# Kernel tuning notes

Measured on AMD Instinct MI355X. Metric: run time of the kernel, lower is better.

Reference implementation:

```python
import math
import jax
import jax.numpy as jnp
from jax import lax
import numpy as np

D_MODEL = 1024
BATCH = 8
SEQ = 2048
DEPTH = 4

GRID_W = 64
CTX_LEN = 256
N_EVEN = (DEPTH + 1) // 2
N_ODD = DEPTH // 2

HGRN_HEADS = 4
HGRN_HEAD_DIM = 128
HGRN_WIDTH = HGRN_HEADS * HGRN_HEAD_DIM

MLA_HEADS = 8
MLA_Q_RANK = 384
MLA_KV_RANK = 256
MLA_NOPE = 64
MLA_ROPE = 32
MLA_V = 64

RET_HEADS = 4
RET_QK = 64
RET_V = 128

DIFF_HEADS = 4
DIFF_QK = 64
DIFF_V = 128

FFN_HIDDEN = -(-8 * D_MODEL // (3 * 256)) * 256

EVEN_SIZES = (HGRN_WIDTH,) * 5 + (MLA_Q_RANK, MLA_KV_RANK, MLA_ROPE)
ODD_SIZES = (RET_HEADS * RET_QK, RET_HEADS * RET_QK, RET_HEADS * RET_V, RET_HEADS * RET_V,
             DIFF_HEADS * 2 * DIFF_QK, DIFF_HEADS * 2 * DIFF_QK, DIFF_HEADS * DIFF_V)
EVEN_IN = sum(EVEN_SIZES)
ODD_IN = sum(ODD_SIZES)
MIX_WIDTH = HGRN_WIDTH + MLA_HEADS * MLA_V

CHUNK = 64
Q_BLOCK = 128
ROPE_BASE = 10000.0
EPS = 1e-6


def rms_norm(x, g=None):
    xf = x.astype(jnp.float32)
    y = xf * lax.rsqrt(jnp.mean(xf * xf, axis=-1, keepdims=True) + EPS)
    if g is not None:
        y = y * g.astype(jnp.float32)
    return y.astype(x.dtype)


def split_cols(a, sizes):
    idx = [int(i) for i in np.cumsum(sizes)[:-1]]
    return jnp.split(a, idx, axis=-1)


def rope_1d(x, pos):
    half = x.shape[-1] // 2
    inv = ROPE_BASE ** (-jnp.arange(half, dtype=jnp.float32) / half)
    ang = pos.astype(jnp.float32)[:, None] * inv[None, :]
    shape = (1, x.shape[1]) + (1,) * (x.ndim - 3) + (half,)
    cos = jnp.cos(ang).reshape(shape).astype(x.dtype)
    sin = jnp.sin(ang).reshape(shape).astype(x.dtype)
    x1, x2 = x[..., :half], x[..., half:]
    return jnp.concatenate([x1 * cos - x2 * sin, x1 * sin + x2 * cos], axis=-1)


def rope_2d(x):
    n = x.shape[1]
    rows = n // GRID_W
    row = jnp.repeat(jnp.arange(rows), GRID_W)
    col = jnp.arange(rows * GRID_W) % GRID_W
    half = x.shape[-1] // 2
    return jnp.concatenate([rope_1d(x[..., :half], row), rope_1d(x[..., half:], col)], axis=-1)


def attend(q, k, v, scale):
    s = jnp.einsum('bqhd,bkhd->bhqk', q, k).astype(jnp.float32) * scale
    p = jax.nn.softmax(s, axis=-1).astype(v.dtype)
    return jnp.einsum('bhqk,bkhv->bqhv', p, v)


def diff_attend(q, k, v, scale, lam):
    s = jnp.einsum('bqhmd,bkhmd->bhmqk', q, k).astype(jnp.float32) * scale
    p = jax.nn.softmax(s, axis=-1)
    a = (p[:, :, 0] - lam * p[:, :, 1]).astype(v.dtype)
    return jnp.einsum('bhqk,bkhv->bqhv', a, v)


def sweep_query_blocks(fn, q):
    b, n = q.shape[:2]
    nb = n // Q_BLOCK
    qb = jnp.moveaxis(q.reshape((b, nb, Q_BLOCK) + q.shape[2:]), 1, 0)
    out = lax.map(fn, qb)
    return jnp.moveaxis(out, 0, 1).reshape((b, n) + out.shape[3:])


def gla_scan(q, k, v, log_f, s0):
    b, n, h, _ = q.shape
    dv = v.shape[-1]
    nc = n // CHUNK

    def chunks(a):
        return a.astype(jnp.float32).reshape(b, nc, CHUNK, h, a.shape[-1]).transpose(1, 0, 3, 2, 4)

    causal = jnp.tril(jnp.ones((CHUNK, CHUNK), dtype=bool))[:, :, None]

    def step(S, inp):
        qc, kc, vc, gc = inp
        bcum = jnp.cumsum(gc, axis=2)
        diff = bcum[:, :, :, None, :] - bcum[:, :, None, :, :]
        dec = jnp.where(causal, jnp.exp(jnp.where(causal, diff, 0.0)), 0.0)
        att = jnp.einsum('bhtd,bhsd,bhtsd->bhts', qc, kc, dec)
        o = (jnp.einsum('bhts,bhsv->bhtv', att, vc)
             + jnp.einsum('bhtd,bhdv->bhtv', qc * jnp.exp(bcum), S))
        b_last = bcum[:, :, -1:, :]
        S = (jnp.exp(b_last[:, :, 0, :, None]) * S
             + jnp.einsum('bhsd,bhsv->bhdv', kc * jnp.exp(b_last - bcum), vc))
        return S, o

    S, o = lax.scan(step, s0, (chunks(q), chunks(k), chunks(v), chunks(log_f)))
    o = o.transpose(1, 0, 3, 2, 4).reshape(b, n, h, dv)
    return o.astype(v.dtype), S


def retention_scan(q, k, v, log_gamma, s0):
    b, n, h, _ = q.shape
    dv = v.shape[-1]
    nc = n // CHUNK
    lg = log_gamma.astype(jnp.float32)
    t = jnp.arange(CHUNK, dtype=jnp.float32)
    rel = t[:, None] - t[None, :]
    dmat = jnp.where(rel >= 0, jnp.exp(jnp.maximum(rel, 0.0)[None] * lg[:, None, None]), 0.0)
    q_dec = jnp.exp((t + 1.0)[None, :] * lg[:, None])
    k_dec = jnp.exp((CHUNK - 1.0 - t)[None, :] * lg[:, None])
    c_dec = jnp.exp(CHUNK * lg)

    def chunks(a):
        return a.astype(jnp.float32).reshape(b, nc, CHUNK, h, a.shape[-1]).transpose(1, 0, 3, 2, 4)

    def step(S, inp):
        qc, kc, vc = inp
        att = jnp.einsum('bhtd,bhsd->bhts', qc, kc) * dmat
        o = (jnp.einsum('bhts,bhsv->bhtv', att, vc)
             + jnp.einsum('bhtd,bhdv->bhtv', qc * q_dec[:, :, None], S))
        S = c_dec[:, None, None] * S + jnp.einsum('bhsd,bhsv->bhdv', kc * k_dec[:, :, None], vc)
        return S, o

    S, o = lax.scan(step, s0, (chunks(q), chunks(k), chunks(v)))
    o = o.transpose(1, 0, 3, 2, 4).reshape(b, n, h, dv)
    return o.astype(v.dtype), S


def run_prefix_scan(scan_fn, ctx_seqs, lat_seqs, extra, s0, reverse):
    flip = (lambda a: jnp.flip(a, axis=1)) if reverse else (lambda a: a)
    o_ctx, s_ctx = scan_fn(*[flip(a) for a in ctx_seqs], *extra, s0)
    o_lat, _ = scan_fn(*[flip(a) for a in lat_seqs], *extra, s_ctx)
    return flip(o_ctx), flip(o_lat)


def hgrn2_group(z_lat, z_ctx, lb, norm_g, need_ctx):
    scale = HGRN_HEAD_DIM ** -0.5

    def heads(a):
        return a.reshape(a.shape[:2] + (HGRN_HEADS, HGRN_HEAD_DIM))

    def seqs(z, d):
        q, i, f_fwd, f_bwd, _ = z
        zf = (f_fwd, f_bwd)[d].astype(jnp.float32)
        lb_d = lb[d]
        k = (1.0 - lb_d) * jax.nn.sigmoid(-zf)
        log_f = jax.nn.log_sigmoid(zf) + jnp.log1p(lb_d * jnp.exp(-zf))
        return (heads(q) * scale, heads(k), heads(i), heads(log_f))

    b = z_lat[0].shape[0]
    s0 = jnp.zeros((b, HGRN_HEADS, HGRN_HEAD_DIM, HGRN_HEAD_DIM), jnp.float32)
    fwd = run_prefix_scan(gla_scan, seqs(z_ctx, 0), seqs(z_lat, 0), (), s0, False)
    bwd = run_prefix_scan(gla_scan, seqs(z_ctx, 1), seqs(z_lat, 1), (), s0, True)

    def readout(o, g):
        return (rms_norm(o, norm_g) * jax.nn.silu(heads(g))).reshape(g.shape)

    out_lat = readout(fwd[1] + bwd[1], z_lat[4])
    out_ctx = readout(fwd[0] + bwd[0], z_ctx[4]) if need_ctx else None
    return out_lat, out_ctx


def mla_group(p_lat, p_ctx, q_norm_g, w_uq, kv_norm_g, w_ukv, need_ctx):
    scale = (MLA_NOPE + MLA_ROPE) ** -0.5

    def qkv(p, rotate):
        c_q, c_kv, k_rope = p
        b, n = c_q.shape[:2]
        q = (rms_norm(c_q, q_norm_g) @ w_uq).reshape(b, n, MLA_HEADS, MLA_NOPE + MLA_ROPE)
        kv = (rms_norm(c_kv, kv_norm_g) @ w_ukv).reshape(b, n, MLA_HEADS, MLA_NOPE + MLA_V)
        q_nope, q_rope = q[..., :MLA_NOPE], q[..., MLA_NOPE:]
        k_nope, v = kv[..., :MLA_NOPE], kv[..., MLA_NOPE:]
        k_rope = k_rope[:, :, None, :]
        if rotate:
            q_rope, k_rope = rope_2d(q_rope), rope_2d(k_rope)
        q = jnp.concatenate([q_nope, q_rope], axis=-1)
        k = jnp.concatenate([k_nope, jnp.broadcast_to(k_rope, (b, n, MLA_HEADS, MLA_ROPE))], axis=-1)
        return q, k, v

    q_l, k_l, v_l = qkv(p_lat, True)
    q_c, k_c, v_c = qkv(p_ctx, False)
    k_all = jnp.concatenate([k_c, k_l], axis=1)
    v_all = jnp.concatenate([v_c, v_l], axis=1)
    o_lat = sweep_query_blocks(lambda qb: attend(qb, k_all, v_all, scale), q_l)
    out_lat = o_lat.reshape(o_lat.shape[:2] + (MLA_HEADS * MLA_V,))
    out_ctx = None
    if need_ctx:
        o_ctx = attend(q_c, k_c, v_c, scale)
        out_ctx = o_ctx.reshape(o_ctx.shape[:2] + (MLA_HEADS * MLA_V,))
    return out_lat, out_ctx


def retention_group(p_lat, p_ctx, decay_logits, need_ctx):
    log_gamma = jax.nn.log_sigmoid(decay_logits.astype(jnp.float32))

    def qkv(p, rotate):
        q, k, v, _ = p
        b, n = q.shape[:2]
        q = q.reshape(b, n, RET_HEADS, RET_QK)
        k = k.reshape(b, n, RET_HEADS, RET_QK) * (RET_QK ** -0.5)
        v = v.reshape(b, n, RET_HEADS, RET_V)
        if rotate:
            pos = jnp.arange(n)
            q, k = rope_1d(q, pos), rope_1d(k, pos)
        return q, k, v

    lat = qkv(p_lat, True)
    ctx = qkv(p_ctx, False)
    b = p_lat[0].shape[0]
    s0 = jnp.zeros((b, RET_HEADS, RET_QK, RET_V), jnp.float32)
    fwd = run_prefix_scan(retention_scan, ctx, lat, (log_gamma[0],), s0, False)
    bwd = run_prefix_scan(retention_scan, ctx, lat, (log_gamma[1],), s0, True)

    def readout(o, g):
        gh = g.reshape(g.shape[:2] + (RET_HEADS, RET_V))
        return (rms_norm(o) * jax.nn.silu(gh)).reshape(g.shape)

    out_lat = readout(fwd[1] + bwd[1], p_lat[3])
    out_ctx = readout(fwd[0] + bwd[0], p_ctx[3]) if need_ctx else None
    return out_lat, out_ctx


def diff_group(p_lat, p_ctx, lam_params, subln_g, layer_idx, need_ctx):
    scale = DIFF_QK ** -0.5
    lambda_init = 0.8 - 0.6 * math.exp(-0.3 * layer_idx)
    lp = lam_params.astype(jnp.float32)
    lam = jnp.exp(jnp.sum(lp[0] * lp[1])) - jnp.exp(jnp.sum(lp[2] * lp[3])) + lambda_init

    def qkv(p, rotate):
        q, k, v = p
        b, n = q.shape[:2]
        q = q.reshape(b, n, DIFF_HEADS, 2, DIFF_QK)
        k = k.reshape(b, n, DIFF_HEADS, 2, DIFF_QK)
        v = v.reshape(b, n, DIFF_HEADS, DIFF_V)
        if rotate:
            q, k = rope_2d(q), rope_2d(k)
        return q, k, v
# ... rest of the reference not shown
```

## Files before the change

### kernel.hip

```cpp
#include <hip/hip_runtime.h>
#include <hip/hip_cooperative_groups.h>
#include <cstdio>
#include <cstdint>
namespace cg = cooperative_groups;
#define otid() ({ int t_ = (int)threadIdx.x; asm volatile("" : "+v"(t_)); t_; })
extern __shared__ __attribute__((aligned(16))) unsigned char g_lds_dyn[];
#define ptid() (*(volatile __attribute__((address_space(3))) int*)((__attribute__((address_space(3))) unsigned char*)g_lds_dyn + 131072 + 1024 + 4 * (int)threadIdx.x))
namespace pg8 {
#define PG8_LAS __attribute__((address_space(3)))
typedef unsigned short bf16_t;
typedef short bf16x8 __attribute__((ext_vector_type(8)));
typedef float f32x4 __attribute__((ext_vector_type(4)));
typedef unsigned u32x4 __attribute__((ext_vector_type(4)));
constexpr int BM = 256, BK = 64, HALF = 128, HTB = HALF * BK * 2  , STAGE_BYTES = 8 * HTB, NXCD = 8, WGM = 8;

__host__ __device__ __forceinline__ int lds_byte(int r, int c) { const int st = (r >> 4) * 2 + (c >> 5), rr = r & 15, cc = c & 31, ob = rr * 64 + cc * 2; return st * 1024 + (ob ^ (((ob >> 9) & 1) << 5)); }
__host__ __device__ __forceinline__ void stage_rc(int b, int& R, int& C) { const int st = b / 1024, sb = b % 1024, swz = sb ^ (((sb >> 9) & 1) << 5); R = (st >> 1) * 16 + swz / 64; C = (st & 1) * 32 + (swz % 64) / 2; }
__host__ __device__ __forceinline__ int perm32(int rho) { const int n = rho >> 4, i = rho & 15; return 8 * (i >> 2) + 4 * n + (i & 3); }

struct Unit { int pm, pn; };
struct Gemm { const bf16_t* A; const bf16_t* Bt; int M, N, K; };

struct StaticOrder {
    int nM, nN, nwg, G, c;
// ... 162 lines not shown
            PG8_WAIT_V(6); PG8_BAR; PG8_MMA(1, 1, At, B1); PG8_BAR;
            PG8_LDB(B0, 1, 0); PG8_SCHED; PG8_LDA(At, 1, 0); PG8_STAGE(PG8_SA(0, 1), a2 + hstep, voffA);
            PG8_WAIT_L(8); PG8_BAR; PG8_WAIT_L(0); PG8_MMA(0, 0, At, B0); PG8_BAR; PG8_SCHED;
            PG8_LDB(B1, 1, 1); PG8_STAGE(PG8_SB(1, 0), b3, voffB);
            PG8_BAR; PG8_WAIT_L(0); PG8_MMA(0, 1, At, B1); PG8_BAR;
            PG8_LDA(At, 1, 1); PG8_STAGE(PG8_SA(1, 0), a3, voffA);
            PG8_BAR; PG8_WAIT_L(0); PG8_MMA(1, 0, At, B0); PG8_BAR; PG8_SCHED;
            PG8_STAGE(PG8_SB(1, 1), b3 + hstep, voffB);
            PG8_WAIT_V(6); PG8_BAR; PG8_MMA(1, 1, At, B1); PG8_BAR;
            }
        }
        if constexpr (ALIGN_EPI) { if (wr == 0) PG8_BAR; }
        if constexpr (!Epi::AFTER_DRAIN) { E(acc, cur, wr, wc, fr, fq); S.done(cur); }
        if (!has_next) break;
#pragma unroll
        for (int a = 0; a < 2; ++a)
#pragma unroll
            for (int b = 0; b < 2; ++b)
#pragma unroll
                for (int m = 0; m < 4; ++m)
#pragma unroll
                    for (int n = 0; n < 2; ++n) acc[a][b][m][n] = (f32x4){0.f, 0.f, 0.f, 0.f};
        cur = nxt; cA = nA; cB = nB; ++ui;
        if constexpr (ALIGN_EPI) { if (wr == 1) PG8_BAR; }
    }
    PG8_WAIT_V(0);
    if constexpr (!ALIGN_EPI) { if (wr == 0) PG8_BAR; }
    PG8_BAR;
    if constexpr (Epi::AFTER_DRAIN) { E.fused(acc, cur, wr, wc, fr, fq, lds, wid, lane); S.done(cur); }
#undef PG8_SA
#undef PG8_SB
#undef PG8_STAGE
#undef PG8_LDA
#undef PG8_LDB
#undef PG8_MMA
#undef PG8_WAIT_V
#undef PG8_WAIT_L
#undef PG8_BAR
#undef PG8_SCHED
}
}

typedef unsigned short bf16;
typedef short bf16x8 __attribute__((ext_vector_type(8)));
typedef short s16x4 __attribute__((ext_vector_type(4)));
typedef float f32x4 __attribute__((ext_vector_type(4)));
typedef float f32x16 __attribute__((ext_vector_type(16)));
typedef unsigned u32x4 __attribute__((ext_vector_type(4)));
typedef unsigned u32x2 __attribute__((ext_vector_type(2)));
#define LAS __attribute__((address_space(3)))

constexpr int NB = 8, TPB = 2304, MT = NB * TPB, DM = 1024, NLAT = 2048;
constexpr int NP_E = 3328, NP_O = 3072, FF = 2816;
constexpr float EPSN = 1e-6f;
constexpr size_t MiB = 1u << 20;
constexpr size_t WS_CTL = 0, WS_MOD = 1 * MiB, WS_X = 2 * MiB, WS_H = 74 * MiB, WS_MIX = 110 * MiB, WS_P = 146 * MiB, WS_W = 263 * MiB,
                 WS_OSC = 290 * MiB, WS_KR = 326 * MiB, WS_END = 328 * MiB;
constexpr size_t WS_CQN = WS_MIX, WS_CKVN = WS_MIX + 14 * MiB, WS_DSCR = WS_H;
constexpr size_t W_IN = 0, W_OUT = 13 * MiB / 2, W_GU = 17 * MiB / 2, W_DN = 39 * MiB / 2, W_UQ = 25 * MiB, W_UKV = 25 * MiB + 768 * 1024;
constexpr size_t OUT_KV = 0, OUT_Q = 36 * MiB;
constexpr int LDS_MAIN = 131072, LDS_BYTES = LDS_MAIN + 1024 + 2048;

struct Args { const float* in[23]; float* out; unsigned char* ws; int lo, hi; };
typedef __attribute__((address_space(4))) const Args* KArgP;
__device__ __forceinline__ KArgP kargs() { KArgP p = (KArgP)__builtin_amdgcn_kernarg_segment_ptr(); asm volatile("" : "+s"(p)); return p; }

__device__ __forceinline__ float bf2f(unsigned short h) { return __uint_as_float((unsigned)h << 16); }
__device__ __forceinline__ unsigned f2bf(float f) { unsigned u = __float_as_uint(f); return (u + 0x7fffu + ((u >> 16) & 1u)) >> 16; }
__device__ __forceinline__ unsigned pk2(float lo, float hi) { return f2bf(lo) | (f2bf(hi) << 16); }
__device__ __forceinline__ float wave_sum(float v) {
#pragma unroll
    for (int o = 1; o < 64; o <<= 1) v += __shfl_xor(v, o);
    return v;
}
__device__ __forceinline__ float silu_f(float g) { return g / (1.0f + __expf(-g)); }
__device__ __forceinline__ void sincos_r(float ang, float& s, float& c) {
    float r = ang * 0.15915494309189535f; r = r - __builtin_floorf(r);
    s = __builtin_amdgcn_sinf(r); c = __builtin_amdgcn_cosf(r);
}
__device__ __forceinline__ float inv_freq(int i, int half) { return __builtin_amdgcn_exp2f(-(float)i / (float)half * 13.287712379549449f); }

__device__ __forceinline__ void phase_prep(KArgP a, LAS unsigned char* lds) {
    const int tid = otid(), G = gridDim.x;
    if (blockIdx.x == 0 && tid < 64) ((unsigned*)(a->ws + WS_CTL))[tid] = 0u;
    float* MOD = (float*)(a->ws + WS_MOD);
    LAS float* S = (LAS float*)lds;
    LAS float* R = S + 1024 * 12;
    for (int item = blockIdx.x; item < 192; item += G) {
        const int l = item / 48, n0 = (item % 48) * 128;
        for (int i = tid; i < 9 * 1024; i += 512) { const int w = i >> 10, k = i & 1023; const float v = (w < 8) ? a->in[1][w * 1024 + k] : a->in[3][k]; S[k * 12 + w] = silu_f(v); }
        __syncthreads();
        const int nl = tid & 127, kp = tid >> 7;
        float acc[9];
#pragma unroll
        for (int w = 0; w < 9; ++w) acc[w] = 0.f;
        const float* wp = a->in[4] + (size_t)l * 1024 * 6144 + n0 + nl;
#pragma unroll 4
        for (int k = kp * 256; k < kp * 256 + 256; ++k) {
            const float wv = wp[(size_t)k * 6144];
            const f32x4 s0 = *(const LAS f32x4*)(S + k * 12), s1 = *(const LAS f32x4*)(S + k * 12 + 4); const float s8 = S[k * 12 + 8];
            acc[0] += wv * s0[0]; acc[1] += wv * s0[1]; acc[2] += wv * s0[2]; acc[3] += wv * s0[3];
            acc[4] += wv * s1[0]; acc[5] += wv * s1[1]; acc[6] += wv * s1[2]; acc[7] += wv * s1[3]; acc[8] += wv * s8;
        }
#pragma unroll
        for (int w = 0; w < 9; ++w) R[(kp * 9 + w) * 128 + nl] = acc[w];
        __syncthreads();
        for (int i = tid; i < 9 * 128; i += 512) { const int w = i >> 7, n2 = i & 127;
            const float v = R[(0 * 9 + w) * 128 + n2] + R[(1 * 9 + w) * 128 + n2] + R[(2 * 9 + w) * 128 + n2] + R[(3 * 9 + w) * 128 + n2] + a->in[5][l * 6144 + n0 + n2];
            MOD[(size_t)(l * 9 + w) * 6144 + n0 + n2] = v; }
        __syncthreads();
    }
    f32x4* X4 = (f32x4*)(a->ws + WS_X);
    const size_t total = (size_t)MT * 256, stride = (size_t)G * 512;
    for (size_t i = (size_t)blockIdx.x * 512 + tid; i < total; i += stride) {
        const int row = (int)(i >> 8), c4 = (int)(i & 255); const int b = row / TPB, j = row - b * TPB;
        const f32x4 v = (j < 256) ? ((const f32x4*)a->in[2])[(size_t)(b * 256 + j) * 256 + c4] : ((const f32x4*)a->in[0])[(size_t)(b * NLAT + (j - 256)) * 256 + c4];
        X4[i] = v;
    }
}

__device__ __forceinline__ void transpose_item(const float* W, int K, int N, bf16* WT, int k0, int n0, int drow0, LAS float* scr, int lane) {
#pragma unroll 8
    for (int i = 0; i < 32; ++i) { const int kk = 2 * i + (lane >> 5); scr[kk * 33 + (lane & 31)] = W[(size_t)(k0 + kk) * N + n0 + (lane & 31)]; }
    asm volatile("s_waitcnt lgkmcnt(0)" ::: "memory");
    const int c = lane & 7;
#pragma unroll
    for (int j = 0; j < 4; ++j) { const int n = (lane >> 3) + 8 * j; const LAS float* s = scr + (8 * c) * 33 + n;
        u32x4 o; o.x = pk2(s[0 * 33], s[1 * 33]); o.y = pk2(s[2 * 33], s[3 * 33]); o.z = pk2(s[4 * 33], s[5 * 33]); o.w = pk2(s[6 * 33], s[7 * 33]);
        *(u32x4*)(WT + (size_t)(drow0 + n) * K + k0 + 8 * c) = o; }
    asm volatile("s_waitcnt lgkmcnt(0)" ::: "memory");
}
__device__ __forceinline__ void convert_weights(KArgP a, int layer, LAS unsigned char* lds) {
    const int lane = otid() & 63, wave = otid() >> 6;
    LAS float* scr = (LAS float*)(lds + wave * 8448);
    const int gw = blockIdx.x * 8 + wave, NGW = gridDim.x * 8;
    const bool even = !(layer & 1); const int e = layer >> 1;
    const int nin = even ? 3232 : 3072;
    const float* w_in = even ? a->in[11] + (size_t)e * 1024 * 3232 : a->in[18] + (size_t)e * 1024 * 3072;
    unsigned char* Wb = a->ws + WS_W;
    const int nbin = nin / 32;
    const int I_IN = 16 * nbin, I_OUT = 512, I_G = 16 * 88, I_D = 44 * 32, I_UQ = even ? 6 * 24 : 0, I_UKV = even ? 4 * 32 : 0;
    const int NIT = I_IN + I_OUT + 2 * I_G + I_D + I_UQ + I_UKV;
    for (int it = gw; it < NIT; it += NGW) {
        int r = it;
        if (r < I_IN) { const int kb = r / nbin, nb = r % nbin; transpose_item(w_in, 1024, nin, (bf16*)(Wb + W_IN), 64 * kb, 32 * nb, 32 * nb, scr, lane); continue; } r -= I_IN;
        if (r < I_OUT) { const int kb = r / 32, nb = r % 32; transpose_item(a->in[7] + (size_t)layer * 1024 * 1024, 1024, 1024, (bf16*)(Wb + W_OUT), 64 * kb, 32 * nb, 32 * nb, scr, lane); continue; } r -= I_OUT;
        if (r < I_G) { const int kb = r / 88, nb = r % 88, n0 = 32 * nb; transpose_item(a->in[8] + (size_t)layer * 1024 * FF, 1024, FF, (bf16*)(Wb + W_GU), 64 * kb, n0, (n0 >> 7) * 256 + (n0 & 127), scr, lane); continue; } r -= I_G;
        if (r < I_G) { const int kb = r / 88, nb = r % 88, n0 = 32 * nb; transpose_item(a->in[9] + (size_t)layer * 1024 * FF, 1024, FF, (bf16*)(Wb + W_GU), 64 * kb, n0, (n0 >> 7) * 256 + 128 + (n0 & 127), scr, lane); continue; } r -= I_G;
        if (r < I_D) { const int kb = r / 32, nb = r % 32; transpose_item(a->in[10] + (size_t)layer * FF * 1024, FF, 1024, (bf16*)(Wb + W_DN), 64 * kb, 32 * nb, 32 * nb, scr, lane); continue; } r -= I_D;
        if (r < I_UQ) { const int kb = r / 24, nb = r % 24; transpose_item(a->in[15] + (size_t)e * 384 * 768, 384, 768, (bf16*)(Wb + W_UQ), 64 * kb, 32 * nb, 32 * nb, scr, lane); continue; } r -= I_UQ;
        { const int kb = r / 32, nb = r % 32; transpose_item(a->in[17] + (size_t)e * 256 * 1024, 256, 1024, (bf16*)(Wb + W_UKV), 64 * kb, 32 * nb, 32 * nb, scr, lane); }
    }
}

__device__ __forceinline__ void phase_norm(KArgP a, int layer, int which) {
    const int lane = otid() & 63, wave = otid() >> 6;
    const int gw = blockIdx.x * 8 + wave, NGW = gridDim.x * 8;
    const float* X = (const float*)(a->ws + WS_X); bf16* H = (bf16*)(a->ws + WS_H);
    const float* g = a->in[6] + (layer * 2 + which) * 1024;
    const float* mod = (const float*)(a->ws + WS_MOD) + (size_t)layer * 9 * 6144;
    const int shoff = which ? 3072 : 0, scoff = which ? 4096 : 1024;
    for (int row = gw; row < MT; row += NGW) {
        const int b = row / TPB, j = row - b * TPB, widx = (j < 256) ? 8 : b;
        const f32x4* xr = (const f32x4*)(X + (size_t)row * 1024) + lane;
        f32x4 v[4]; float ss = 0.f;
#pragma unroll
        for (int q = 0; q < 4; ++q) { v[q] = xr[64 * q]; ss += (v[q][0] * v[q][0] + v[q][1] * v[q][1]) + (v[q][2] * v[q][2] + v[q][3] * v[q][3]); }
// ... 340 lines not shown
    const bf16* KR = (const bf16*)(a->ws + WS_KR); bf16* MIX = (bf16*)(a->ws + WS_MIX);
    const int row0 = b * TPB + qb * 256, krow0 = b * TPB, NT = qb ? 36 : 4;
    const int row = row0 + wid * 32 + r32;
    const bf16* Qw = Qb + (size_t)row * 768 + h * 96;
    bf16x8 qr[6];
#pragma unroll
    for (int d0 = 0; d0 < 4; ++d0) qr[d0] = *(const bf16x8*)(Qw + d0 * 16 + hi * 8);
    const int t = (qb - 1) * 256 + wid * 32 + r32;
#pragma unroll
    for (int d0 = 4; d0 < 6; ++d0) {
        const bf16x8 x1 = *(const bf16x8*)(Qw + d0 * 16), x2 = *(const bf16x8*)(Qw + d0 * 16 + 8);
        if (qb) { const float pos = (float)(d0 == 4 ? (t >> 6) : (t & 63)); unsigned short ov[8];
#pragma unroll
            for (int i = 0; i < 8; ++i) { float s, c; sincos_r(pos * inv_freq(i, 8), s, c); const float f1 = bf2f((unsigned short)x1[i]), f2 = bf2f((unsigned short)x2[i]);
                ov[i] = (unsigned short)f2bf(hi ? (f1 * s + f2 * c) : (f1 * c - f2 * s)); }
            qr[d0] = (bf16x8){(short)ov[0], (short)ov[1], (short)ov[2], (short)ov[3], (short)ov[4], (short)ov[5], (short)ov[6], (short)ov[7]};
        } else qr[d0] = hi ? x2 : x1;
    }
    f32x16 o[2] = {}; float l_reg;
    const float scale = 0.10206207261596575f;
    attn_core<96, 64, 256>(qr, KV + (size_t)krow0 * 1024 + h * 128, 1024, KR + (size_t)krow0 * 32, 32, KV + (size_t)krow0 * 1024 + h * 128 + 64, 1024,
                           NT, scale * 1.4426950408889634f, 8.f / scale, lds, o, l_reg, tid);
    float* li_l = (float*)(lds + 2 * 64 * 64 * 2 + 2 * 64 * 256) + wid * 64;
    if (hi == 0) li_l[r32] = l_reg; asm volatile("s_waitcnt lgkmcnt(0)" ::: "memory");
#pragma unroll
    for (int r = 0; r < 16; ++r) { const int orow = crow(r, hi); const float rl = __builtin_amdgcn_rcpf(li_l[orow]);
        bf16* op = MIX + (size_t)(row0 + wid * 32 + orow) * 1024 + 512 + h * 64 + r32;
        op[0] = (bf16)f2bf(o[0][r] * rl); op[32] = (bf16)f2bf(o[1][r] * rl); }
}
__device__ __forceinline__ void diff_item(KArgP a, int layer, int b, int h, int qb, char* lds) {
    const int tid = ptid(), wid = tid >> 6, lane = tid & 63, r32 = lane & 31, hi = lane >> 5;
    const bf16* P = (const bf16*)(a->ws + WS_P); bf16* MIX = (bf16*)(a->ws + WS_MIX);
    float* DS = (float*)a->out + (size_t)blockIdx.x * 80 * 512;
    const int row0 = b * TPB + qb * 256, krow0 = b * TPB, NT = qb ? 36 : 4, o_ = layer >> 1;
    const int row = row0 + wid * 32 + r32;
    const float* lp = a->in[20] + o_ * 256;
    const float lam_init = 0.8f - 0.6f * __expf(-0.3f * (float)layer);
    const float lam = __expf(wave_sum(lp[lane] * lp[64 + lane])) - __expf(wave_sum(lp[128 + lane] * lp[192 + lane])) + lam_init;
    const float scale = 0.125f;
    float* li_l = (float*)(lds + 2 * 64 * 64 * 2 + 2 * 64 * 128) + wid * 64;
#pragma unroll 1
    for (int pp = 0; pp < 4; ++pp) {
        const int m = pp >> 1, vh = pp & 1;
        const bf16* Qw = P + (size_t)row * NP_O + 1536 + h * 128 + m * 64;
        bf16x8 qr[4];
#pragma unroll
        for (int d0 = 0; d0 < 4; ++d0) qr[d0] = *(const bf16x8*)(Qw + d0 * 16 + hi * 8);
        f32x16 o[2] = {};
        float l_reg;
        const bf16* Kp = P + (size_t)krow0 * NP_O + 2048 + h * 128 + m * 64;
        attn_core<64, 64, 128>(qr, Kp, NP_O, Kp, NP_O, P + (size_t)krow0 * NP_O + 2560 + h * 128 + vh * 64, NP_O,
                               NT, scale * 1.4426950408889634f, 8.f / scale, lds, o, l_reg, tid);
        if (hi == 0) li_l[r32] = l_reg; asm volatile("s_waitcnt lgkmcnt(0)" ::: "memory");
        float* dsb = DS + tid; asm volatile("" : "+v"(dsb));
        if (m == 0) {
#pragma unroll
            for (int r = 0; r < 16; ++r) { const float rl = __builtin_amdgcn_rcpf(li_l[crow(r, hi)]);
#pragma unroll
                for (int d = 0; d < 2; ++d) dsb[(size_t)(vh * 32 + d * 16 + r) * 512] = o[d][r] * rl; }
        } else {
#pragma unroll
            for (int r = 0; r < 16; ++r) { const float rl = __builtin_amdgcn_rcpf(li_l[crow(r, hi)]); float s = 0.f;
#pragma unroll
                for (int d = 0; d < 2; ++d) { const float v = dsb[(size_t)(vh * 32 + d * 16 + r) * 512] - lam * (o[d][r] * rl); o[d][r] = v; s += v * v; }
                s += __shfl_xor(s, 16); s += __shfl_xor(s, 8); s += __shfl_xor(s, 4); s += __shfl_xor(s, 2); s += __shfl_xor(s, 1);
                if (vh == 0) { dsb[(size_t)(64 + r) * 512] = s; dsb[(size_t)(0 * 16 + r) * 512] = o[0][r]; dsb[(size_t)(1 * 16 + r) * 512] = o[1][r]; }
                else {
                    const float rs = __builtin_amdgcn_rsqf((s + dsb[(size_t)(64 + r) * 512]) * (1.f / 128.f) + EPSN) * (1.f - lam_init);
                    const float* sg = a->in[21] + o_ * 128;
                    bf16* op = MIX + (size_t)(row0 + wid * 32 + crow(r, hi)) * 1024 + 512 + h * 128 + r32;
                    op[0]  = (bf16)f2bf(dsb[(size_t)(0 * 16 + r) * 512] * rs * sg[r32]);
                    op[32] = (bf16)f2bf(dsb[(size_t)(1 * 16 + r) * 512] * rs * sg[32 + r32]);
                    op[64] = (bf16)f2bf(o[0][r] * rs * sg[64 + r32]);
                    op[96] = (bf16)f2bf(o[1][r] * rs * sg[96 + r32]); }
            }
        }
        asm volatile("s_waitcnt vmcnt(0) lgkmcnt(0)" ::: "memory");
    }
}

__device__ __forceinline__ void phase_mixer(KArgP a, int layer, unsigned char* ldsg) {
    LAS unsigned char* lds = (LAS unsigned char*)ldsg;
    volatile LAS unsigned* flag = (volatile LAS unsigned*)(lds + LDS_MAIN);
    unsigned* ctr = (unsigned*)(a->ws + WS_CTL) + layer;
    const bool even = !(layer & 1), need_ctx = layer < 3;
    const int n_lat = even ? 512 : 256, n_ctx = need_ctx ? (even ? 64 : 32) : 0, total = 64 + n_lat + n_ctx;
    for (;;) {
        __syncthreads();
        if (ptid() == 0) *flag = atomicAdd(ctr, 1u);
        __syncthreads();
        const int item = (int)*flag;
        if (item >= total) break;
#ifndef SKIP_SCAN
        if (item < 64) { if (even) scan_item<128, true>(a, layer, item, lds); else scan_item<64, false>(a, layer, item, lds); }
#else
        if (item < 64) {}
#endif
        else { int b_, h_, qb_;
            if (item < 64 + n_lat) { const int i = item - 64; qb_ = 1 + (i & 7); if (even) { b_ = i >> 6; h_ = (i >> 3) & 7; } else { b_ = i >> 5; h_ = (i >> 3) & 3; } }
            else { const int i = item - 64 - n_lat; qb_ = 0; if (even) { b_ = i >> 3; h_ = i & 7; } else { b_ = i >> 2; h_ = i & 3; } }
#ifndef SKIP_ATTN
            if (even) mla_item(a, b_, h_, qb_, (char*)ldsg); else diff_item(a, layer, b_, h_, qb_, (char*)ldsg);
#endif
        }
    }
}

__global__ void __launch_bounds__(512, 2) mega_fwd(Args a_) {
    extern __shared__ __attribute__((aligned(16))) unsigned char lds_raw[];
    LAS unsigned char* lds = (LAS unsigned char*)lds_raw;
    ((LAS int*)(lds + LDS_MAIN + 1024))[threadIdx.x] = (int)threadIdx.x;
    __syncthreads();
    cg::grid_group grid = cg::this_grid();
    int ph = 0;
    const int plo = a_.lo, phi = a_.hi;
#define PH_BEGIN if (ph >= plo && ph < phi) { KArgP a = kargs(); int bx = (int)blockIdx.x, G = (int)gridDim.x; asm volatile("" : "+s"(bx), "+s"(G)); (void)bx; (void)G;
#define PH_END   if (ph + 1 < phi) grid.sync(); } ++ph;

    PH_BEGIN phase_prep(a, lds); PH_END

    for (int layer = 0; layer < 4; ++layer) {
        const bool even = !(layer & 1);
        const int np = even ? NP_E : NP_O;
        PH_BEGIN phase_norm(a, layer, 0); convert_weights(a, layer, lds); PH_END
#ifndef SKIP_G1
        PH_BEGIN { bf16* H = (bf16*)(a->ws + WS_H); bf16* MIX = (bf16*)(a->ws + WS_MIX); bf16* P = (bf16*)(a->ws + WS_P); float* X = (float*)(a->ws + WS_X); unsigned char* Wb = a->ws + WS_W; const float* mod = (const float*)(a->ws + WS_MOD) + (size_t)layer * 9 * 6144; (void)H; (void)MIX; (void)P; (void)X; (void)mod; pg8::Gemm g{H, (const bf16*)(Wb + W_IN), MT, np, 1024}; pg8::StaticOrder S; S.init(MT, np, G, bx);
                   pg8::EpiBf16<0> E{P, np, nullptr, 0, 0, 1.f};
                   pg8::gemm_phase<pg8::EpiBf16<0>, pg8::StaticOrder, true, true>(lds, g, S, E); } PH_END
#else
        ++ph;
#endif
        PH_BEGIN if (even) phase_post_even(a, layer); else phase_post_odd(a, layer); PH_END
#ifndef SKIP_G3
        if (even) {
            PH_BEGIN { bf16* H = (bf16*)(a->ws + WS_H); bf16* MIX = (bf16*)(a->ws + WS_MIX); bf16* P = (bf16*)(a->ws + WS_P); float* X = (float*)(a->ws + WS_X); unsigned char* Wb = a->ws + WS_W; const float* mod = (const float*)(a->ws + WS_MOD) + (size_t)layer * 9 * 6144; (void)H; (void)MIX; (void)P; (void)X; (void)mod; pg8::Gemm g{(const bf16*)(a->ws + WS_CQN), (const bf16*)(Wb + W_UQ), MT, 768, 384}; pg8::StaticOrder S; S.init(MT, 768, G, bx);
                       pg8::EpiBf16<0> E{(bf16*)((unsigned char*)a->out + OUT_Q), 768, nullptr, 0, 0, 1.f};
                       pg8::gemm_phase<pg8::EpiBf16<0>, pg8::StaticOrder, true, true>(lds, g, S, E); }
                     { unsigned char* Wb = a->ws + WS_W; pg8::Gemm g{(const bf16*)(a->ws + WS_CKVN), (const bf16*)(Wb + W_UKV), MT, 1024, 256}; pg8::StaticOrder S; S.init(MT, 1024, G, bx);
                       pg8::EpiBf16<0> E{(bf16*)((unsigned char*)a->out + OUT_KV), 1024, nullptr, 0, 0, 1.f};
                       pg8::gemm_phase<pg8::EpiBf16<0>, pg8::StaticOrder, true, true>(lds, g, S, E); } PH_END
        } else { ++ph; }
#else
        ++ph;
#endif
        PH_BEGIN phase_mixer(a, layer, lds_raw); PH_END
        PH_BEGIN phase_readout(a, layer); PH_END
#ifndef SKIP_G6
        PH_BEGIN { bf16* H = (bf16*)(a->ws + WS_H); bf16* MIX = (bf16*)(a->ws + WS_MIX); bf16* P = (bf16*)(a->ws + WS_P); float* X = (float*)(a->ws + WS_X); unsigned char* Wb = a->ws + WS_W; const float* mod = (const float*)(a->ws + WS_MOD) + (size_t)layer * 9 * 6144; (void)H; (void)MIX; (void)P; (void)X; (void)mod; pg8::Gemm g{MIX, (const bf16*)(Wb + W_OUT), MT, 1024, 1024}; pg8::StaticOrder S; S.init(MT, 1024, G, bx);
                   pg8::EpiResid E{X, mod, 2048};
                   pg8::gemm_phase<pg8::EpiResid, pg8::StaticOrder, true, true>(lds, g, S, E); } PH_END
#else
        ++ph;
#endif
        PH_BEGIN phase_norm(a, layer, 1); PH_END
#ifndef SKIP_G8
        PH_BEGIN { bf16* H = (bf16*)(a->ws + WS_H); bf16* MIX = (bf16*)(a->ws + WS_MIX); bf16* P = (bf16*)(a->ws + WS_P); float* X = (float*)(a->ws + WS_X); unsigned char* Wb = a->ws + WS_W; const float* mod = (const float*)(a->ws + WS_MOD) + (size_t)layer * 9 * 6144; (void)H; (void)MIX; (void)P; (void)X; (void)mod; pg8::Gemm g{H, (const bf16*)(Wb + W_GU), MT, 2 * FF, 1024}; pg8::StaticOrder S; S.init(MT, 2 * FF, G, bx);
                   pg8::EpiSwiGLU E{P, FF};
                   pg8::gemm_phase<pg8::EpiSwiGLU, pg8::StaticOrder, true, true>(lds, g, S, E); } PH_END
#else
        ++ph;
#endif
#ifndef SKIP_G9
        PH_BEGIN { bf16* H = (bf16*)(a->ws + WS_H); bf16* MIX = (bf16*)(a->ws + WS_MIX); bf16* P = (bf16*)(a->ws + WS_P); float* X = (float*)(a->ws + WS_X); unsigned char* Wb = a->ws + WS_W; const float* mod = (const float*)(a->ws + WS_MOD) + (size_t)layer * 9 * 6144; (void)H; (void)MIX; (void)P; (void)X; (void)mod; pg8::Gemm g{P, (const bf16*)(Wb + W_DN), MT, 1024, FF}; pg8::StaticOrder S; S.init(MT, 1024, G, bx);
                   pg8::EpiResid E{X, mod, 5120};
                   pg8::gemm_phase<pg8::EpiResid, pg8::StaticOrder, true, true>(lds, g, S, E); } PH_END
#else
        ++ph;
#endif
    }
    PH_BEGIN phase_final(a); PH_END
#undef PH_BEGIN
#undef PH_END
}
constexpr int NPH = 1 + 4 * 10 + 1;

extern "C" void kernel_launch(void* const* d_in, const int* in_sizes, int n_in, void* d_out, int out_size, void* d_ws, size_t ws_size, hipStream_t stream) {
    static int grid = 0;
    if (grid == 0) {
        if (n_in != 23 || ws_size < WS_END || out_size != NB * NLAT * DM) { fprintf(stderr, "kernel_launch: unexpected shapes: n_in %d ws %zu (need %zu) out %d\n", n_in, ws_size, (size_t)WS_END, out_size); grid = -1; return; }
        int dev = 0, cus = 0, per_cu = 0;
        hipGetDevice(&dev); hipDeviceGetAttribute(&cus, hipDeviceAttributeMultiprocessorCount, dev);
        if (hipFuncSetAttribute((const void*)mega_fwd, hipFuncAttributeMaxDynamicSharedMemorySize, LDS_BYTES) != hipSuccess) { fprintf(stderr, "kernel_launch: hipFuncSetAttribute failed\n"); grid = -1; return; }
        if (hipOccupancyMaxActiveBlocksPerMultiprocessor(&per_cu, (const void*)mega_fwd, 512, LDS_BYTES) != hipSuccess || per_cu < 1) { fprintf(stderr, "kernel_launch: occupancy query says %d\n", per_cu); per_cu = 1; }
        (void)hipGetLastError();
        grid = cus;
    }
    if (grid < 0) return;
    Args a{};
    for (int i = 0; i < 23; ++i) a.in[i] = (const float*)d_in[i];
    a.out = (float*)d_out; a.ws = (unsigned char*)d_ws; a.lo = 0; a.hi = NPH;
    void* kargv[] = {&a};
    hipError_t e = hipLaunchCooperativeKernel((const void*)mega_fwd, dim3(grid), dim3(512), kargv, LDS_BYTES, stream);
    if (e != hipSuccess) fprintf(stderr, "kernel_launch: cooperative launch failed: %s (grid %d)\n", hipGetErrorString(e), grid);
}
```

Before: 5.274 ms.

## Replace cooperative grid.sync with hierarchical per-XCD atomic barrier

Adds a two-level barrier in which blocks first arrive on a per-XCD counter and one leader per XCD then joins a top-level counter, replacing grid.sync between phases after the first. It aims to cut the cost of grid-wide synchronisation across the many phase boundaries by reducing contention on a single global atomic. The barrier needs counter initialisation in the prep phase and has a spin timeout fallback, which risks correctness if the memory fences are insufficient. Probe macros for double syncs and a duplicated mixer phase are also added but are off by default.

```diff
diff --git a/kernel.hip b/kernel.hip
--- a/kernel.hip
+++ b/kernel.hip
@@ -268,7 +268,7 @@
 
 __device__ __forceinline__ void phase_prep(KArgP a, LAS unsigned char* lds) {
     const int tid = otid(), G = gridDim.x;
-    if (blockIdx.x == 0 && tid < 64) ((unsigned*)(a->ws + WS_CTL))[tid] = 0u;
+    if (blockIdx.x == 0) { if (tid < 64) ((unsigned*)(a->ws + WS_CTL))[tid] = 0u; for (int i = tid; i < 3456; i += 512) ((unsigned*)(a->ws + WS_CTL))[4096 + i] = 0u; }
     float* MOD = (float*)(a->ws + WS_MOD);
     LAS float* S = (LAS float*)lds;
     LAS float* R = S + 1024 * 12;
@@ -775,7 +775,7 @@
 __device__ __forceinline__ void phase_mixer(KArgP a, int layer, unsigned char* ldsg) {
     LAS unsigned char* lds = (LAS unsigned char*)ldsg;
     volatile LAS unsigned* flag = (volatile LAS unsigned*)(lds + LDS_MAIN);
-    unsigned* ctr = (unsigned*)(a->ws + WS_CTL) + layer;
+    unsigned* ctr = (unsigned*)(a->ws + WS_CTL) + layer; layer &= 7;
     const bool even = !(layer & 1), need_ctx = layer < 3;
     const int n_lat = even ? 512 : 256, n_ctx = need_ctx ? (even ? 64 : 32) : 0, total = 64 + n_lat + n_ctx;
     for (;;) {
@@ -799,16 +799,90 @@
     }
 }
 
+#define XB_TMO      128
+#define XB_XCNT(j)  (256  + 64 * (j))
+#define XB_XSUB(j)  (1280 + 64 * (j))
+#define XB_XGEN(j)  (2304 + 64 * (j))
+#define XB_TOP      3328
+#define XB_TOPGEN   3392
+#define XCD_BAR_WORDS 3456
+#define XB_SPIN_CAP (1u << 18)
+
+__device__ __forceinline__ unsigned xb_ld(unsigned* p)              { return __hip_atomic_load(p, __ATOMIC_RELAXED, __HIP_MEMORY_SCOPE_AGENT); }
+__device__ __forceinline__ unsigned xb_add(unsigned* p, unsigned v) { return __hip_atomic_fetch_add(p, v, __ATOMIC_RELAXED, __HIP_MEMORY_SCOPE_AGENT); }
+__device__ __forceinline__ unsigned xb_xcc_id() { return (unsigned)__builtin_amdgcn_s_getreg((3 << 11) | 20) & 0xFu; }
+#define XB_SPIN(cond, bar) do { unsigned _sp = 0; while (cond) { __builtin_amdgcn_s_sleep(1); \
+    if ((++_sp & 255u) == 0u) { if (xb_ld(&(bar)[XB_TMO])) break; if (_sp > XB_SPIN_CAP) { atomicAdd(&(bar)[XB_TMO], 1u); break; } } } } while (0)
+
+struct XcdBarrier {
+    unsigned* bar; unsigned x;
+    volatile LAS unsigned* st;
+};
+
+__device__ __forceinline__ XcdBarrier xcd_barrier_post(unsigned* bar, volatile LAS unsigned* st) {
+    XcdBarrier b; b.bar = bar; b.x = xb_xcc_id(); b.st = st;
+    if (threadIdx.x == 0) (void)xb_add(&bar[XB_XCNT(b.x)], 1u);
+    return b;
+}
+__device__ __forceinline__ void xcd_barrier_complete(unsigned* bar, unsigned x, unsigned& nloc, unsigned& nx) {
+    const unsigned G = gridDim.x * gridDim.y * gridDim.z;
+    unsigned sum, cnt, mine, sp = 0u;
+    for (;;) {
+        sum = 0u; cnt = 0u; mine = 0u;
+#pragma unroll
+        for (unsigned j = 0; j < 16; ++j) { const unsigned c = xb_ld(&bar[XB_XCNT(j)]); sum += c; cnt += (c > 0u) ? 1u : 0u; mine = (j == x) ? c : mine; }
+        if (sum == G) break;
+        __builtin_amdgcn_s_sleep(1);
+        if ((++sp & 255u) == 0u) { if (xb_ld(&bar[XB_TMO])) break; if (sp > XB_SPIN_CAP) { atomicAdd(&bar[XB_TMO], 1u); break; } }
+    }
+    nloc = mine > 0u ? mine : 1u; nx = cnt > 0u ? cnt : 1u;
+}
+
+__device__ __forceinline__ void xcd_barrier(const XcdBarrier& b) {
+    asm volatile("s_waitcnt vmcnt(0)" ::: "memory");
+    __syncthreads();
+    if (threadIdx.x == 0) {
+        unsigned* bar = b.bar;
+        __builtin_amdgcn_s_waitcnt(0);
+        unsigned nloc = b.st[0], nx = b.st[1];
+        if (nloc == 0u) { xcd_barrier_complete(bar, b.x, nloc, nx); b.st[0] = nloc; b.st[1] = nx; }
+        const unsigned old = xb_add(&bar[XB_XSUB(b.x)], 1u);
+        const unsigned gen = old / nloc;
+        if (old + 1u == (gen + 1u) * nloc) {
+            __builtin_amdgcn_fence(__ATOMIC_RELEASE, "agent");
+            asm volatile("s_waitcnt vmcnt(0)" ::: "memory");
+            const unsigned og = xb_add(&bar[XB_TOP], 1u);
+            const unsigned tg = og / nx;
+            if (og + 1u == (tg + 1u) * nx) xb_add(&bar[XB_TOPGEN], 1u);
+            else XB_SPIN(xb_ld(&bar[XB_TOPGEN]) == tg, bar);
+            __builtin_amdgcn_fence(__ATOMIC_ACQUIRE, "agent");
+            xb_add(&bar[XB_XGEN(b.x)], 1u);
+            asm volatile("s_waitcnt vmcnt(0)" ::: "memory");
+        } else {
+            XB_SPIN(xb_ld(&bar[XB_XGEN(b.x)]) == gen, bar);
+            __builtin_amdgcn_fence(__ATOMIC_ACQUIRE, "agent");
+            asm volatile("s_waitcnt vmcnt(0)" ::: "memory");
+        }
+    }
+    __syncthreads();
+}
+
 __global__ void __launch_bounds__(512, 2) mega_fwd(Args a_) {
     extern __shared__ __attribute__((aligned(16))) unsigned char lds_raw[];
     LAS unsigned char* lds = (LAS unsigned char*)lds_raw;
     ((LAS int*)(lds + LDS_MAIN + 1024))[threadIdx.x] = (int)threadIdx.x;
+    if (threadIdx.x < 4) ((LAS unsigned*)(lds + LDS_MAIN + 64))[threadIdx.x] = 0u;
     __syncthreads();
+    XcdBarrier xbar; xbar.bar = nullptr; xbar.x = 0; xbar.st = nullptr; bool xb_ready = false;
     cg::grid_group grid = cg::this_grid();
     int ph = 0;
     const int plo = a_.lo, phi = a_.hi;
 #define PH_BEGIN if (ph >= plo && ph < phi) { KArgP a = kargs(); int bx = (int)blockIdx.x, G = (int)gridDim.x; asm volatile("" : "+s"(bx), "+s"(G)); (void)bx; (void)G;
-#define PH_END   if (ph + 1 < phi) grid.sync(); } ++ph;
+#ifdef PROBE_SYNC2
+#define PH_END   if (ph + 1 < phi) { grid.sync(); grid.sync(); } } ++ph;
+#else
+#define PH_END   if (ph + 1 < phi) { if (!xb_ready) { grid.sync(); xbar = xcd_barrier_post((unsigned*)(a->ws + WS_CTL) + 4096, (volatile LAS unsigned*)(lds + LDS_MAIN + 64)); xb_ready = true; } else xcd_barrier(xbar); } } ++ph;
+#endif
 
     PH_BEGIN phase_prep(a, lds); PH_END
 
@@ -835,6 +909,10 @@
         } else { ++ph; }
 #else
         ++ph;
+#endif
+#ifdef PROBE_MIX2
+        PH_BEGIN phase_mixer(a, layer + 8, lds_raw); grid.sync(); PH_END
+        --ph;
 #endif
         PH_BEGIN phase_mixer(a, layer, lds_raw); PH_END
         PH_BEGIN phase_readout(a, layer); PH_END
```

Result: faster. 4.530 ms (-14.1%).
